# Kernel tuning notes

Hardware: AMD Instinct MI355X
Metric: run time of the kernel (lower is better)

The kernel has to match this reference:

```python
"""Hybrid diffusion / flow-matching backbone block over latent tokens (2 layers).

Inputs:
  x      (BATCH, SEQ, D_MODEL)      noisy latent tokens, flattened grid (row = t // GRID_W, col = t % GRID_W)
  c      (BATCH, D_MODEL)           per-sample conditioning vector (adaLN)
  ctx    (BATCH, CTX_LEN, D_MODEL)  context tokens (un-noised prefix through the same layers)
  c_ctx  (D_MODEL,)                 learned constant conditioning vector for context tokens
  + per-layer weights
Output:
  (BATCH, SEQ, D_MODEL) latent stream after the final RMSNorm.

Layer 0: Conformer convolution module || multi-scale pooling mixer (one combined input
projection, channel groups concatenated into one output projection), then squared-ReLU MLP.
Layer 1: grouped-query attention with QK RMSNorm and 2-D axial rotary positions, latent queries
attend to all context keys + all latent keys in one softmax (128-query blocks), then MLP.
"""
import jax, jax.numpy as jnp
from jax import lax

D_MODEL = 2048
BATCH = 1
SEQ = 8192
DEPTH = 2

GRID_W = 64
CTX_LEN = 256
N_MOD = 6
EPS = 1e-6
D_CONV = D_MODEL // 2
CONV_WIDTH = 31
D_POOL = D_MODEL // 2
POOL_WINDOWS = (2, 4, 8, 16)
N_POOL_GROUPS = len(POOL_WINDOWS)
POOL_GROUP = D_POOL // N_POOL_GROUPS
D_IN0 = 2 * D_CONV + D_POOL
HEAD_DIM = 128
N_HEADS = D_MODEL // HEAD_DIM
N_KV_HEADS = 4
GROUP = N_HEADS // N_KV_HEADS
D_Q = N_HEADS * HEAD_DIM
D_KV = N_KV_HEADS * HEAD_DIM
Q_BLOCK = 128
ROPE_AXIS = HEAD_DIM // 2
ROPE_THETA = 10000.0
ATTN_SCALE = HEAD_DIM ** -0.5
D_FF = 4 * D_MODEL


def _rmsnorm(x, g=None):
    xf = x.astype(jnp.float32)
    y = (xf * lax.rsqrt(jnp.mean(xf * xf, axis=-1, keepdims=True) + EPS)).astype(x.dtype)
    return y if g is None else y * g


def _layernorm(x, g, b):
    xf = x.astype(jnp.float32)
    mu = jnp.mean(xf, axis=-1, keepdims=True)
    var = jnp.mean(jnp.square(xf - mu), axis=-1, keepdims=True)
    return ((xf - mu) * lax.rsqrt(var + EPS)).astype(x.dtype) * g + b


def _adaln(cond, w, b):
    return jnp.split(jax.nn.silu(cond) @ w + b, N_MOD, axis=-1)


def _modulate(h, shift, scale):
    return h * (1 + scale) + shift


def _conformer_conv(a, gate, conv_w, conv_b, ln_g, ln_b):
    u = a * jax.nn.sigmoid(gate)
    u = lax.conv_general_dilated(
        u, conv_w[:, None, :], window_strides=(1,),
        padding=((CONV_WIDTH // 2, CONV_WIDTH // 2),),
        dimension_numbers=("NWC", "WIO", "NWC"),
        feature_group_count=D_CONV) + conv_b
    return jax.nn.silu(_layernorm(u, ln_g, ln_b))


def _pool_mixer(u, pool_w, pool_scale):
    b, n, _ = u.shape
    uf = u.astype(jnp.float32)
    cs = jnp.concatenate([jnp.zeros((b, 1, D_POOL), jnp.float32), jnp.cumsum(uf, axis=1)], axis=1)
    t = jnp.arange(n)
    means = []
    for g, w in enumerate(POOL_WINDOWS):
        lo = jnp.maximum(t - w // 2, 0)
        hi = jnp.minimum(t - w // 2 + w, n)
        cs_g = cs[..., g * POOL_GROUP:(g + 1) * POOL_GROUP]
        cnt = (hi - lo).astype(jnp.float32)[None, :, None]
        means.append((jnp.take(cs_g, hi, axis=1) - jnp.take(cs_g, lo, axis=1)) / cnt)
    d = (jnp.concatenate(means, axis=-1) - uf).astype(u.dtype)
    d = d.reshape(b, n, N_POOL_GROUPS, POOL_GROUP)
    y = jnp.einsum("bngc,gcd->bngd", d, pool_w).reshape(b, n, D_POOL)
    return y * pool_scale


def _conv_pool_mixer(h, in_w, conv_w, conv_b, ln_g, ln_b, pool_w, pool_scale, out_w):
    a, gate, u = jnp.split(h @ in_w, [D_CONV, 2 * D_CONV], axis=-1)
    y = jnp.concatenate([_conformer_conv(a, gate, conv_w, conv_b, ln_g, ln_b),
                         _pool_mixer(u, pool_w, pool_scale)], axis=-1)
    return y @ out_w


def _rope_axis(xa, pos):
    half = ROPE_AXIS // 2
    freqs = ROPE_THETA ** (-jnp.arange(half, dtype=jnp.float32) / half)
    ang = pos[:, None] * freqs[None, :]
    cos = jnp.cos(ang)[None, :, None, :]
    sin = jnp.sin(ang)[None, :, None, :]
    x1 = xa[..., :half].astype(jnp.float32)
    x2 = xa[..., half:].astype(jnp.float32)
    return jnp.concatenate([x1 * cos - x2 * sin, x1 * sin + x2 * cos], axis=-1).astype(xa.dtype)


def _rope_2d(x, pos_row, pos_col):
    return jnp.concatenate([_rope_axis(x[..., :ROPE_AXIS], pos_row),
                            _rope_axis(x[..., ROPE_AXIS:], pos_col)], axis=-1)


def _gqa_block(qb, k, v):
    s = jnp.einsum("bkgqd,bksd->bkgqs", qb, k, preferred_element_type=jnp.float32) * ATTN_SCALE
    p = jax.nn.softmax(s, axis=-1).astype(v.dtype)
    return jnp.einsum("bkgqs,bksd->bkgqd", p, v)


def _attention_mixer(h, hc, pos_row, pos_col, qkv_w, q_norm_g, k_norm_g, out_w, with_ctx_out):
    b, n, _ = h.shape
    nc = hc.shape[1]
    q, k, v = jnp.split(h @ qkv_w, [D_Q, D_Q + D_KV], axis=-1)
    q = _rope_2d(_rmsnorm(q.reshape(b, n, N_HEADS, HEAD_DIM), q_norm_g), pos_row, pos_col)
    k = _rope_2d(_rmsnorm(k.reshape(b, n, N_KV_HEADS, HEAD_DIM), k_norm_g), pos_row, pos_col)
    v = v.reshape(b, n, N_KV_HEADS, HEAD_DIM)
    if with_ctx_out:
        qc, kc, vc = jnp.split(hc @ qkv_w, [D_Q, D_Q + D_KV], axis=-1)
    else:
        kc, vc = jnp.split(hc @ qkv_w[:, D_Q:], [D_KV], axis=-1)
    kc = _rmsnorm(kc.reshape(b, nc, N_KV_HEADS, HEAD_DIM), k_norm_g)
    vc = vc.reshape(b, nc, N_KV_HEADS, HEAD_DIM)
    k_all = jnp.concatenate([kc, k], axis=1).transpose(0, 2, 1, 3)
    v_all = jnp.concatenate([vc, v], axis=1).transpose(0, 2, 1, 3)
    nb = n // Q_BLOCK
    qb = q.reshape(b, nb, Q_BLOCK, N_KV_HEADS, GROUP, HEAD_DIM).transpose(1, 0, 3, 4, 2, 5)
    o = lax.map(lambda blk: _gqa_block(blk, k_all, v_all), qb)
    o = o.transpose(1, 0, 4, 2, 3, 5).reshape(b, n, D_Q)
    y = o @ out_w
    if with_ctx_out:
        qc = _rmsnorm(qc.reshape(b, nc, N_KV_HEADS, GROUP, HEAD_DIM), q_norm_g).transpose(0, 2, 3, 1, 4)
        oc = _gqa_block(qc, kc.transpose(0, 2, 1, 3), vc.transpose(0, 2, 1, 3))
        yc = oc.transpose(0, 3, 1, 2, 4).reshape(b, nc, D_Q) @ out_w
        return y, yc
    return y, None


def _sqrelu_mlp(h, w1, w2):
    return jnp.square(jax.nn.relu(h @ w1)) @ w2


def setup_inputs(seed: int = 0) -> dict:
    key = jax.random.key(seed)
    ks = jax.random.split(key, 32)

    def nrm(k, shape, s):
        return jax.random.normal(k, shape, jnp.float32) * s

    return {
        "x": nrm(ks[0], (BATCH, SEQ, D_MODEL), 1.0),
        "c": nrm(ks[1], (BATCH, D_MODEL), 1.0),
        "ctx": nrm(ks[2], (BATCH, CTX_LEN, D_MODEL), 1.0),
        "c_ctx": nrm(ks[3], (D_MODEL,), 1.0),
        "l0_ada_w": nrm(ks[4], (D_MODEL, N_MOD * D_MODEL), 0.5 * D_MODEL ** -0.5),
        "l0_ada_b": nrm(ks[5], (N_MOD * D_MODEL,), 0.02),
        "l0_in_w": nrm(ks[6], (D_MODEL, D_IN0), D_MODEL ** -0.5),
        "l0_conv_w": nrm(ks[7], (CONV_WIDTH, D_CONV), CONV_WIDTH ** -0.5),
        "l0_conv_b": nrm(ks[8], (D_CONV,), 0.02),
        "l0_conv_ln_g": 1.0 + nrm(ks[9], (D_CONV,), 0.05),
        "l0_conv_ln_b": nrm(ks[10], (D_CONV,), 0.02),
        "l0_pool_w": nrm(ks[11], (N_POOL_GROUPS, POOL_GROUP, POOL_GROUP), POOL_GROUP ** -0.5),
        "l0_pool_scale": 1.0 + nrm(ks[12], (D_POOL,), 0.1),
        "l0_out_w": nrm(ks[13], (D_CONV + D_POOL, D_MODEL), (D_CONV + D_POOL) ** -0.5),
        "l0_mlp_w1": nrm(ks[14], (D_MODEL, D_FF), D_MODEL ** -0.5),
        "l0_mlp_w2": nrm(ks[15], (D_FF, D_MODEL), D_FF ** -0.5),
        "l1_ada_w": nrm(ks[16], (D_MODEL, N_MOD * D_MODEL), 0.5 * D_MODEL ** -0.5),
        "l1_ada_b": nrm(ks[17], (N_MOD * D_MODEL,), 0.02),
        "l1_qkv_w": nrm(ks[18], (D_MODEL, D_Q + 2 * D_KV), D_MODEL ** -0.5),
        "l1_q_norm_g": 1.0 + nrm(ks[19], (HEAD_DIM,), 0.05),
        "l1_k_norm_g": 1.0 + nrm(ks[20], (HEAD_DIM,), 0.05),
        "l1_out_w": nrm(ks[21], (D_Q, D_MODEL), D_Q ** -0.5),
        "l1_mlp_w1": nrm(ks[22], (D_MODEL, D_FF), D_MODEL ** -0.5),
        "l1_mlp_w2": nrm(ks[23], (D_FF, D_MODEL), D_FF ** -0.5),
        "final_g": 1.0 + nrm(ks[24], (D_MODEL,), 0.05),
    }


def reference(x, c, ctx, c_ctx,
              l0_ada_w, l0_ada_b, l0_in_w, l0_conv_w, l0_conv_b, l0_conv_ln_g, l0_conv_ln_b,
              l0_pool_w, l0_pool_scale, l0_out_w, l0_mlp_w1, l0_mlp_w2,
              l1_ada_w, l1_ada_b, l1_qkv_w, l1_q_norm_g, l1_k_norm_g, l1_out_w,
              l1_mlp_w1, l1_mlp_w2, final_g):
    n = x.shape[1]
    rows = n // GRID_W
    pos_row = jnp.repeat(jnp.arange(rows), GRID_W).astype(jnp.float32)
    pos_col = jnp.tile(jnp.arange(GRID_W), rows).astype(jnp.float32)

    layers = (
        (l0_ada_w, l0_ada_b,
         (l0_in_w, l0_conv_w, l0_conv_b, l0_conv_ln_g, l0_conv_ln_b, l0_pool_w, l0_pool_scale, l0_out_w),
         l0_mlp_w1, l0_mlp_w2),
        (l1_ada_w, l1_ada_b,
         (l1_qkv_w, l1_q_norm_g, l1_k_norm_g, l1_out_w),
         l1_mlp_w1, l1_mlp_w2),
    )

    for i in range(DEPTH):
        ada_w, ada_b, mix_p, w1, w2 = layers[i]
        last = i == DEPTH - 1
        sh1, sc1, g1, sh2, sc2, g2 = [m[:, None, :] for m in _adaln(c, ada_w, ada_b)]
        csh1, csc1, cg1, csh2, csc2, cg2 = _adaln(c_ctx, ada_w, ada_b)
        h = _modulate(_rmsnorm(x), sh1, sc1)
        hc = _modulate(_rmsnorm(ctx), csh1, csc1)
        if i % 2 == 0:
            y = _conv_pool_mixer(h, *mix_p)
            yc = None if last else _conv_pool_mixer(hc, *mix_p)
        else:
            y, yc = _attention_mixer(h, hc, pos_row, pos_col, *mix_p, with_ctx_out=not last)
        x = x + g1 * y
        x = x + g2 * _sqrelu_mlp(_modulate(_rmsnorm(x), sh2, sc2), w1, w2)
        if not last:
            ctx = ctx + cg1 * yc
            ctx = ctx + cg2 * _sqrelu_mlp(_modulate(_rmsnorm(ctx), csh2, csc2), w1, w2)

    return _rmsnorm(x, final_g)
```

## Files before the change

kernel.hip:

```cpp
#include <hip/hip_runtime.h>
#include <hip/hip_cooperative_groups.h>
#include <hip/hip_bf16.h>
#include <cstdio>
#include <cstdint>
namespace cg = cooperative_groups;

#define LAS __attribute__((address_space(3)))
typedef unsigned short bf16_t;
typedef short bf16x8 __attribute__((ext_vector_type(8)));
typedef short s16x4 __attribute__((ext_vector_type(4)));
typedef float f32x4 __attribute__((ext_vector_type(4)));
typedef float f32x2 __attribute__((ext_vector_type(2)));
typedef float f32x16 __attribute__((ext_vector_type(16)));
typedef unsigned u32x4 __attribute__((ext_vector_type(4)));
typedef unsigned u32x2 __attribute__((ext_vector_type(2)));

constexpr int DM = 2048, SEQ = 8192, CTX = 256, MT = SEQ + CTX  , DFF = 8192, DIN = 3072;
constexpr int NMODV = 6 * DM;
constexpr float EPS = 1e-6f;

constexpr size_t MiB = 1u << 20;
constexpr size_t WS_MODS = 1 * MiB;
constexpr size_t WS_WIN0 = 2 * MiB, WS_WOUT0 = 14 * MiB, WS_WUP0 = 22 * MiB, WS_WDN0 = 54 * MiB;
constexpr size_t WS_WQKV1 = 86 * MiB, WS_WOUT1 = 98 * MiB, WS_WUP1 = 106 * MiB, WS_WDN1 = 138 * MiB, WS_WPOOL = 170 * MiB;
constexpr size_t WS_XR = 172 * MiB;
constexpr size_t WS_XN = 238 * MiB;
constexpr size_t WS_R = 272 * MiB;
constexpr size_t WS_GLU = WS_R, WS_U = WS_R + 33 * MiB, WS_YC = WS_R + 66 * MiB, WS_D = WS_R + 99 * MiB;
constexpr size_t WS_Q = WS_R, WS_K = WS_R + 32 * MiB, WS_V = WS_R + 41 * MiB, WS_O = WS_R + 50 * MiB;
constexpr size_t WS_QKVRAW = 404 * MiB;
constexpr size_t WS_END = 504 * MiB;

constexpr int LDS_BYTES = 147456;

__device__ __forceinline__ unsigned cvt_pk_bf16(float lo, float hi) { unsigned r; asm volatile("v_cvt_pk_bf16_f32 %0, %1, %2" : "=v"(r) : "v"(lo), "v"(hi)); return r; }
__device__ __forceinline__ float wave_sum(float v) {
#pragma unroll
    for (int o = 1; o < 64; o <<= 1) v += __shfl_xor(v, o);
    return v;
}
__device__ __forceinline__ float sigmoidf_(float g) { return 1.0f / (1.0f + __expf(-g)); }

namespace pg8 {
constexpr int BM = 256, BK = 64, HALF = 128, HTB = HALF * BK * 2, STAGE_BYTES = 8 * HTB, NXCD = 8, WGM = 8;
__host__ __device__ __forceinline__ int lds_byte(int r, int c) { const int st = (r >> 4) * 2 + (c >> 5), rr = r & 15, cc = c & 31, ob = rr * 64 + cc * 2; return st * 1024 + (ob ^ (((ob >> 9) & 1) << 5)); }
__host__ __device__ __forceinline__ void stage_rc(int b, int& R, int& C) { const int st = b / 1024, sb = b % 1024, swz = sb ^ (((sb >> 9) & 1) << 5); R = (st >> 1) * 16 + swz / 64; C = (st & 1) * 32 + (swz % 64) / 2; }
__host__ __device__ __forceinline__ int perm32(int rho) { const int n = rho >> 4, i = rho & 15; return 8 * (i >> 2) + 4 * n + (i & 3); }

struct Unit { int pm, pn; };
struct Gemm { const bf16_t* A; const bf16_t* Bt; int M, N, K, lda, ldb, a_pn_off; };

struct StaticOrder {
    int nM, nN, nwg, G, c;
    __host__ __device__ void init(int M, int N, int G_, int c_) { nM = M / BM; nN = N / BM; nwg = nM * nN; G = G_; c = c_; }
    __host__ __device__ bool next(int i, Unit& u) const {
        const long L = (long)i * G + c; if (L >= nwg) return false;
        int wgid = (int)L; { const int q = nwg / NXCD, r = nwg % NXCD, xcd = wgid % NXCD, off = wgid / NXCD; wgid = (xcd < r ? xcd * (q + 1) : r * (q + 1) + (xcd - r) * q) + off; }
        const int nig = WGM * nN, gid = wgid / nig, fm = gid * WGM, gsz = (nM - fm) < WGM ? (nM - fm) : WGM;
        u.pm = fm + ((wgid % nig) % gsz); u.pn = (wgid % nig) / gsz; return true;
    }
};

typedef f32x4 Acc[2][2][4][2];

template <int ACT, bool HAS_SCALE> struct EpiBf16 {
    static constexpr bool PERM = true;
    bf16_t* O; int ldc; int col_off; const float* scale;
    __device__ __forceinline__ void operator()(const Acc& acc, const Unit& u, int wr, int wc, int fr, int fq) const {
        const int row0 = u.pm * BM + wr * 64 + fr; const int col0 = u.pn * BM + wc * 32 + 8 * fq;
        f32x4 sv[2][2];
        if constexpr (HAS_SCALE) {
#pragma unroll
        for (int bj = 0; bj < 2; ++bj)
#pragma unroll
// ... 280 lines not shown
#define SLOAD(i, k0) do { sr_[i].vs0 = ld8(&Vh[(long)((k0) + sr) * LDK + sc]); sr_[i].vs1 = ld8(&Vh[(long)((k0) + 32 + sr) * LDK + sc]); \
    sr_[i].ks0 = ld8(&Kh[(long)((k0) + sr) * LDK + sc]); sr_[i].ks1 = ld8(&Kh[(long)((k0) + 32 + sr) * LDK + sc]); } while (0)
#define SWRITE(b, i) do { *(bf16x8*)((char*)V_lds + (b) * SHM_V + vst0) = sr_[i].vs0;          \
    *(bf16x8*)((char*)V_lds + (b) * SHM_V + vst1) = sr_[i].vs1; int kc = sc * 2;               \
    *(bf16x8*)((char*)K_lds + (b) * SHM_K + KSWZ(sr, kc)) = sr_[i].ks0;                       \
    *(bf16x8*)((char*)K_lds + (b) * SHM_K + KSWZ(32 + sr, kc)) = sr_[i].ks1; } while (0)
#define SWAIT() asm volatile("s_waitcnt vmcnt(4)" ::: "memory")
#define RESC(a) do { if (__any((a) < 1.f)) { if (hi == 0) al_l[r32] = (a); asm volatile("s_waitcnt lgkmcnt(0)" ::: "memory"); \
    for (int d = 0; d < 4; ++d) for (int r = 0; r < 16; ++r) o[d][r] *= al_l[crow(r, hi)]; } } while (0)
  f32x16 pA0, pA1, pB0, pB1; float mnA, mnB, alA, alB; bf16x8 pa0, pa1, pa2, pa3; const int NT = seq / KVBLK;
  constexpr int SE = 0, SO = 1;
  SLOAD(SE, 0); asm volatile("s_waitcnt vmcnt(0)" ::: "memory"); SWRITE(0, SE); __syncthreads();
  qkt(pA0, pA1, K_lds, qr, r32, hi); partialSM(pA0, pA1, m_reg, mnA, alA);
  SLOAD(SO, KVBLK); if (2 < NT) SLOAD(SE, 2 * KVBLK);
  SWAIT(); SWRITE(1, SO); __syncthreads();
  for (int j = 1; j + 1 < NT; j += 2) {
    SBAR(); qkt(pB0, pB1, (bf16*)((char*)K_lds + SHM_K), qr, r32, hi);
    finishSM(pA0, pA1, alA, l_reg, pa0, pa1, pa2, pa3); SBAR();
    SLOAD(SO, (j + 2) * KVBLK); SBAR();
    pv_d0(o, vb0, pa0, pa1, pa2, pa3); partialSM(pB0, pB1, m_reg, mnB, alB);
    __syncthreads(); SWAIT(); SWRITE(0, SE);
    RESC(alB); __syncthreads();
    SBAR(); qkt(pA0, pA1, K_lds, qr, r32, hi);
    finishSM(pB0, pB1, alB, l_reg, pa0, pa1, pa2, pa3); SBAR();
    if (j + 3 < NT) SLOAD(SE, (j + 3) * KVBLK); SBAR();
    pv_d0(o, vb0 + (int)SHM_V, pa0, pa1, pa2, pa3); partialSM(pA0, pA1, m_reg, mnA, alA);
    __syncthreads(); SWAIT(); SWRITE(1, SO);
    RESC(alA); __syncthreads();
  }
  SBAR(); qkt(pB0, pB1, (bf16*)((char*)K_lds + SHM_K), qr, r32, hi);
  finishSM(pA0, pA1, alA, l_reg, pa0, pa1, pa2, pa3); SBAR();
  pv_d0(o, vb0, pa0, pa1, pa2, pa3); partialSM(pB0, pB1, m_reg, mnB, alB);
  __syncthreads(); RESC(alB);
  finishSM(pB0, pB1, alB, l_reg, pa0, pa1, pa2, pa3); SBAR();
  pv_d0(o, vb0 + (int)SHM_V, pa0, pa1, pa2, pa3);
  if (hi == 0) li_l[r32] = l_reg; asm volatile("s_waitcnt lgkmcnt(0)" ::: "memory");
  float rli[16];
#pragma unroll
  for (int r = 0; r < 16; ++r) rli[r] = __builtin_amdgcn_rcpf(li_l[crow(r, hi)]);
  bf16* Ow = Ob + (long)(wid * QBLK) * LDO;
#pragma unroll
  for (int r = 0; r < 16; ++r) { int orow = crow(r, hi);
    for (int d0 = 0; d0 < 4; ++d0) Ow[(long)orow * LDO + d0 * 32 + r32] = __float2bfloat16(o[d0][r] * rli[r]); }
  __syncthreads();
#undef SLOAD
#undef SWRITE
#undef SWAIT
#undef RESC
}
#undef KSWZ
#undef SBAR
}

__device__ __forceinline__ void transpose_item(const float* W, int K, int N, bf16_t* WT, int glu_perm, LAS float* scr, int item, int lane, const float* colscale = nullptr) {
    const int nblk = N / 32, kb = item / nblk, nb = item % nblk, k0 = 64 * kb, n0 = 32 * nb;
    int r0 = n0;
    if (glu_perm && n0 < 2048) { const int half = n0 >> 10, ch = n0 & 1023; r0 = (ch >> 7) * 256 + half * 128 + (ch & 127); }
    const float csc = colscale ? colscale[n0 + (lane & 31)] : 1.0f;
#pragma unroll 8
    for (int i = 0; i < 32; ++i) { const int kk = 2 * i + (lane >> 5); scr[kk * 33 + (lane & 31)] = W[(size_t)(k0 + kk) * N + n0 + (lane & 31)] * csc; }
    asm volatile("s_waitcnt lgkmcnt(0)" ::: "memory");
    const int c = lane & 7;
#pragma unroll
    for (int j = 0; j < 4; ++j) { const int n = (lane >> 3) + 8 * j; const LAS float* s = scr + (8 * c) * 33 + n;
        u32x4 o; o.x = cvt_pk_bf16(s[0 * 33], s[1 * 33]); o.y = cvt_pk_bf16(s[2 * 33], s[3 * 33]); o.z = cvt_pk_bf16(s[4 * 33], s[5 * 33]); o.w = cvt_pk_bf16(s[6 * 33], s[7 * 33]);
        *(u32x4*)(WT + (size_t)(r0 + n) * K + k0 + 8 * c) = o; }
    asm volatile("s_waitcnt lgkmcnt(0)" ::: "memory");
}

__device__ __forceinline__ void norm_mod_row(const float* xrow, const float* sh, const float* sc, bf16_t* orow, int lane) {
    const f32x4* xr = (const f32x4*)xrow + lane; f32x4 v[8]; float s = 0.f;
#pragma unroll
    for (int j = 0; j < 8; ++j) { v[j] = xr[64 * j]; s += (v[j].x * v[j].x + v[j].y * v[j].y) + (v[j].z * v[j].z + v[j].w * v[j].w); }
    const float rstd = 1.0f / sqrtf(wave_sum(s) * (1.f / DM) + EPS);
    u32x2* o8 = (u32x2*)orow + lane;
#pragma unroll
    for (int j = 0; j < 8; ++j) { const f32x4 a = ((const f32x4*)sc)[lane + 64 * j], b = ((const f32x4*)sh)[lane + 64 * j]; const f32x4 y = v[j] * rstd * (a + 1.0f) + b;
        u32x2 w; w.x = cvt_pk_bf16(y.x, y.y); w.y = cvt_pk_bf16(y.z, y.w); o8[64 * j] = w; }
}

template <int W> __device__ __forceinline__ void pool_chunk(const float* U, bf16_t* Dd, int row0, int seq_lo, int seq_hi, int ch) {
    f32x2 in[W + 7];
#pragma unroll
    for (int i = 0; i < W + 7; ++i) { const int r = row0 - W / 2 + i; const bool ok = (r >= seq_lo) && (r < seq_hi);
        in[i] = ok ? *(const f32x2*)(U + (size_t)r * 1024 + ch) : (f32x2){0.f, 0.f}; }
#pragma unroll
    for (int o = 0; o < 8; ++o) { f32x2 s = {0.f, 0.f};
#pragma unroll
        for (int j = 0; j < W; ++j) s += in[o + j];
        const int t = row0 + o; const int lo = max(t - W / 2, seq_lo), hi = min(t - W / 2 + W, seq_hi); const float inv = 1.0f / (float)(hi - lo);
        const f32x2 d = s * inv - in[o + W / 2];
        *(unsigned*)(Dd + (size_t)t * 1024 + ch) = cvt_pk_bf16(d.x, d.y); }
}

struct Params { const float* in[25]; float* out; unsigned char* ws; };

__global__ void __launch_bounds__(512, 2) fwd_mega(Params p) {
    extern __shared__ __attribute__((aligned(16))) unsigned char lds_raw[];
    cg::grid_group grid = cg::this_grid();
    LAS unsigned char* lds = (LAS unsigned char*)lds_raw;
    const int G = gridDim.x, bx = blockIdx.x;
#define PHASE_BEGIN() int tid = threadIdx.x; asm volatile("" : "+v"(tid)); size_t wz_ = 0; asm volatile("" : "+s"(wz_)); unsigned char* ws = p.ws + wz_; \
    const int lane = tid & 63, wave = __builtin_amdgcn_readfirstlane(tid >> 6); const int gw = bx * 8 + wave, NGW = G * 8; (void)lane; (void)gw; (void)NGW; \
    float* MODS = (float*)(ws + WS_MODS); (void)MODS
#define DEFP(T, name, off) T* name = (T*)(ws + (off))
#define MOD(l, cnd, chunk) (MODS + ((l) * 2 + (cnd)) * NMODV + (chunk) * DM)

    {
        PHASE_BEGIN();
        LAS float* sS = (LAS float*)lds;
        LAS float* red = (LAS float*)(lds + 16384);
        for (int k = tid; k < DM; k += 512) { const float a = p.in[1][k], b = p.in[3][k]; sS[k] = a / (1.0f + expf(-a)); sS[DM + k] = b / (1.0f + expf(-b)); }
        __syncthreads();
        const int cgi = tid & 7, ks = tid >> 3;
        for (int item = bx; item < 768; item += G) {
            const int l = item / 384, col0 = (item % 384) * 32;
            const float* Wa = l ? p.in[16] : p.in[4]; const float* bvec = l ? p.in[17] : p.in[5];
            f32x4 a0 = {0.f, 0.f, 0.f, 0.f}, a1 = {0.f, 0.f, 0.f, 0.f};
            const float* wp = Wa + (size_t)(ks * 32) * NMODV + col0 + cgi * 4;
#pragma unroll 8
            for (int kk = 0; kk < 32; ++kk) { const f32x4 w = *(const f32x4*)(wp + (size_t)kk * NMODV); const float s0 = sS[ks * 32 + kk], s1 = sS[DM + ks * 32 + kk]; a0 += w * s0; a1 += w * s1; }
            *(LAS f32x4*)(red + (ks * 8 + cgi) * 8) = a0; *(LAS f32x4*)(red + (ks * 8 + cgi) * 8 + 4) = a1;
            __syncthreads();
            if (tid < 64) { float s = 0.f;
#pragma unroll 8
                for (int q = 0; q < 64; ++q) s += red[q * 64 + tid];
                const int cnd = (tid >> 2) & 1, colj = (tid >> 3) * 4 + (tid & 3);
                MODS[(l * 2 + cnd) * NMODV + col0 + colj] = s + bvec[col0 + colj]; }
            __syncthreads();
        }
        __syncthreads();
        LAS float* scr = (LAS float*)(lds + wave * 16384);
        constexpr int I_IN = 32 * 96, I_OUT = 32 * 64, I_UP = 32 * 256, I_DN = 128 * 64, I_PW = 4 * 8;
        constexpr int NITEMS = 2 * (I_IN + I_OUT + I_UP + I_DN) + 4 * I_PW;
        for (int it = gw; it < NITEMS; it += NGW) {
            int r = it;
            if (r < I_IN) { transpose_item(p.in[6], DM, DIN, (bf16_t*)(ws + WS_WIN0), 1, scr, r, lane); continue; } r -= I_IN;
            if (r < I_OUT) { transpose_item(p.in[13], DM, DM, (bf16_t*)(ws + WS_WOUT0), 0, scr, r, lane); continue; } r -= I_OUT;
            if (r < I_UP) { transpose_item(p.in[14], DM, DFF, (bf16_t*)(ws + WS_WUP0), 0, scr, r, lane); continue; } r -= I_UP;
            if (r < I_DN) { transpose_item(p.in[15], DFF, DM, (bf16_t*)(ws + WS_WDN0), 0, scr, r, lane); continue; } r -= I_DN;
            if (r < I_IN) { transpose_item(p.in[18], DM, DIN, (bf16_t*)(ws + WS_WQKV1), 0, scr, r, lane); continue; } r -= I_IN;
            if (r < I_OUT) { transpose_item(p.in[21], DM, DM, (bf16_t*)(ws + WS_WOUT1), 0, scr, r, lane); continue; } r -= I_OUT;
            if (r < I_UP) { transpose_item(p.in[22], DM, DFF, (bf16_t*)(ws + WS_WUP1), 0, scr, r, lane); continue; } r -= I_UP;
            if (r < I_DN) { transpose_item(p.in[23], DFF, DM, (bf16_t*)(ws + WS_WDN1), 0, scr, r, lane); continue; } r -= I_DN;
            { const int gidx = r / I_PW; transpose_item(p.in[11] + (size_t)gidx * 65536, 256, 256, (bf16_t*)(ws + WS_WPOOL) + (size_t)gidx * 65536, 0, scr, r % I_PW, lane, p.in[12] + gidx * 256); }
        }
    }
    grid.sync();

    {
        PHASE_BEGIN(); DEFP(bf16_t, XN, WS_XN);
        for (int row = gw; row < MT; row += NGW) {
            const bool isc = row >= SEQ;
            norm_mod_row(isc ? p.in[2] + (size_t)(row - SEQ) * DM : p.in[0] + (size_t)row * DM, MOD(0, isc ? 1 : 0, 0), MOD(0, isc ? 1 : 0, 1), XN + (size_t)row * DM, lane);
        }
    }
    grid.sync();

    {
        PHASE_BEGIN(); DEFP(bf16_t, XN, WS_XN); DEFP(bf16_t, W_IN0, WS_WIN0); DEFP(float, GLU, WS_GLU); DEFP(float, U, WS_U);
        pg8::Gemm g{XN, W_IN0, MT, DIN, DM, DM, DM, 0}; pg8::StaticOrder S; S.init(MT, DIN, G, bx);
        pg8::EpiGlu E{GLU, U};
        pg8::gemm_phase<pg8::EpiGlu, true, true>(lds, g, S, E, tid);
    }
    grid.sync();

    {
        PHASE_BEGIN(); DEFP(float, GLU, WS_GLU); DEFP(float, U, WS_U); DEFP(bf16_t, YC, WS_YC); DEFP(bf16_t, Dd, WS_D);
        const int ch = 2 * tid;
        f32x2 cw[31];
#pragma unroll
        for (int j = 0; j < 31; ++j) cw[j] = *(const f32x2*)(p.in[7] + j * 1024 + ch);
        const f32x2 cb = *(const f32x2*)(p.in[8] + ch), lg = *(const f32x2*)(p.in[9] + ch), lb = *(const f32x2*)(p.in[10] + ch);
        LAS float* red1 = (LAS float*)lds; LAS float* red2 = (LAS float*)(lds + 256);
        for (int chunk = bx; chunk < MT / 8; chunk += G) {
            const int row0 = chunk * 8; const int seq_lo = row0 < SEQ ? 0 : SEQ, seq_hi = row0 < SEQ ? SEQ : MT;
            f32x2 acc[8];
#pragma unroll
            for (int o = 0; o < 8; ++o) acc[o] = cb;
#pragma unroll
            for (int i = 0; i < 38; ++i) { const int r = row0 - 15 + i; const bool ok = (r >= seq_lo) && (r < seq_hi);
                const f32x2 xv = ok ? *(const f32x2*)(GLU + (size_t)r * 1024 + ch) : (f32x2){0.f, 0.f};
#pragma unroll
                for (int o = 0; o < 8; ++o) { const int j = i - o; if (j >= 0 && j < 31) acc[o] += xv * cw[j]; } }
            float s[8];
#pragma unroll
            for (int o = 0; o < 8; ++o) s[o] = wave_sum(acc[o].x + acc[o].y);
            if (lane == 0) {
#pragma unroll
                for (int o = 0; o < 8; ++o) red1[wave * 8 + o] = s[o]; }
            __syncthreads();
#pragma unroll
            for (int o = 0; o < 8; ++o) { float t = 0.f;
#pragma unroll
                for (int w = 0; w < 8; ++w) t += red1[w * 8 + o];
                const float mean = t * (1.f / 1024.f); acc[o] = acc[o] - mean; s[o] = wave_sum(acc[o].x * acc[o].x + acc[o].y * acc[o].y); }
            if (lane == 0) {
#pragma unroll
                for (int o = 0; o < 8; ++o) red2[wave * 8 + o] = s[o]; }
            __syncthreads();
#pragma unroll
            for (int o = 0; o < 8; ++o) { float t = 0.f;
#pragma unroll
                for (int w = 0; w < 8; ++w) t += red2[w * 8 + o];
                const float rstd = 1.0f / sqrtf(t * (1.f / 1024.f) + EPS);
                const f32x2 y = acc[o] * rstd * lg + lb;
                const float y0 = y.x * sigmoidf_(y.x), y1 = y.y * sigmoidf_(y.y);
                *(unsigned*)(YC + (size_t)(row0 + o) * DM + ch) = cvt_pk_bf16(y0, y1); }
            const int pg = wave >> 1;
            if (pg == 0) pool_chunk<2>(U, Dd, row0, seq_lo, seq_hi, ch);
            else if (pg == 1) pool_chunk<4>(U, Dd, row0, seq_lo, seq_hi, ch);
            else if (pg == 2) pool_chunk<8>(U, Dd, row0, seq_lo, seq_hi, ch);
            else pool_chunk<16>(U, Dd, row0, seq_lo, seq_hi, ch);
        }
    }
    grid.sync();

    {
        PHASE_BEGIN(); DEFP(bf16_t, Dd, WS_D); DEFP(bf16_t, W_POOL, WS_WPOOL); DEFP(bf16_t, YC, WS_YC);
        pg8::Gemm g{Dd, W_POOL, MT, 1024, 256, 1024, 256, 256}; pg8::StaticOrder S; S.init(MT, 1024, G, bx);
        pg8::EpiBf16<0, false> E{YC, DM, 1024, nullptr};
        pg8::gemm_phase<pg8::EpiBf16<0, false>, true, true>(lds, g, S, E, tid);
    }
    grid.sync();

    {
        PHASE_BEGIN(); DEFP(bf16_t, YC, WS_YC); DEFP(bf16_t, W_OUT0, WS_WOUT0); DEFP(float, XR, WS_XR);
        pg8::Gemm g{YC, W_OUT0, MT, DM, DM, DM, DM, 0}; pg8::StaticOrder S; S.init(MT, DM, G, bx);
        pg8::EpiRes E{p.in[0], p.in[2], MOD(0, 0, 2), MOD(0, 1, 2), XR};
        pg8::gemm_phase<pg8::EpiRes, true, true>(lds, g, S, E, tid);
    }
    grid.sync();

    {
        PHASE_BEGIN(); DEFP(bf16_t, XN, WS_XN); DEFP(float, XR, WS_XR);
        for (int row = gw; row < MT; row += NGW) {
            const int cnd = row >= SEQ ? 1 : 0;
            norm_mod_row(XR + (size_t)row * DM, MOD(0, cnd, 3), MOD(0, cnd, 4), XN + (size_t)row * DM, lane);
        }
    }
    grid.sync();

    {
        PHASE_BEGIN(); DEFP(bf16_t, XN, WS_XN); DEFP(bf16_t, W_UP0, WS_WUP0); DEFP(bf16_t, H, WS_R);
        pg8::Gemm g{XN, W_UP0, MT, DFF, DM, DM, DM, 0}; pg8::StaticOrder S; S.init(MT, DFF, G, bx);
        pg8::EpiBf16<1, false> E{H, DFF, 0, nullptr};
        pg8::gemm_phase<pg8::EpiBf16<1, false>, true, true>(lds, g, S, E, tid);
    }
    grid.sync();

    {
        PHASE_BEGIN(); DEFP(bf16_t, H, WS_R); DEFP(bf16_t, W_DN0, WS_WDN0); DEFP(float, XR, WS_XR);
        pg8::Gemm g{H, W_DN0, MT, DM, DFF, DFF, DFF, 0}; pg8::StaticOrder S; S.init(MT, DM, G, bx);
        pg8::EpiRes E{XR, XR + (size_t)SEQ * DM, MOD(0, 0, 5), MOD(0, 1, 5), XR};
        pg8::gemm_phase<pg8::EpiRes, true, true>(lds, g, S, E, tid);
    }
    grid.sync();

    {
        PHASE_BEGIN(); DEFP(bf16_t, XN, WS_XN); DEFP(float, XR, WS_XR);
        for (int row = gw; row < MT; row += NGW) {
            const int cnd = row >= SEQ ? 1 : 0;
            norm_mod_row(XR + (size_t)row * DM, MOD(1, cnd, 0), MOD(1, cnd, 1), XN + (size_t)row * DM, lane);
        }
    }
    grid.sync();

    {
        PHASE_BEGIN(); DEFP(bf16_t, XN, WS_XN); DEFP(bf16_t, W_QKV1, WS_WQKV1); DEFP(float, QKVRAW, WS_QKVRAW);
        pg8::Gemm g{XN, W_QKV1, MT, DIN, DM, DM, DM, 0}; pg8::StaticOrder S; S.init(MT, DIN, G, bx);
        pg8::EpiF32 E{QKVRAW, DIN};
        pg8::gemm_phase<pg8::EpiF32, true, true>(lds, g, S, E, tid);
    }
    grid.sync();

    {
        PHASE_BEGIN(); DEFP(float, QKVRAW, WS_QKVRAW); DEFP(bf16_t, Qb, WS_Q); DEFP(bf16_t, Kb, WS_K); DEFP(bf16_t, Vb, WS_V);
        const int ax = lane >> 5, fi = lane & 31, d1 = ax * 64 + fi, d2 = d1 + 32;
        const float freq = exp2f(-(float)fi * (13.287712379549449f / 32.0f));
        const float gq1 = p.in[19][d1], gq2 = p.in[19][d2], gk1 = p.in[20][d1], gk2 = p.in[20][d2];
        for (int row = gw; row < MT; row += NGW) {
            const bool isc = row >= SEQ; const float* src = QKVRAW + (size_t)row * DIN;
            float cs = 1.f, sn = 0.f;
            if (!isc) { const float pos = (float)(ax == 0 ? (row >> 6) : (row & 63)); const float ang = pos * freq; cs = cosf(ang); sn = sinf(ang); }
            const int krow = isc ? row - SEQ : CTX + row;
            if (!isc) {
                for (int h = 0; h < 16; ++h) { const float x1 = src[h * 128 + d1], x2 = src[h * 128 + d2];
                    const float rstd = 1.0f / sqrtf(wave_sum(x1 * x1 + x2 * x2) * (1.f / 128.f) + EPS);
                    const float y1 = x1 * rstd * gq1, y2 = x2 * rstd * gq2;
                    const float o1 = y1 * cs - y2 * sn, o2 = y1 * sn + y2 * cs;
                    const unsigned pk = cvt_pk_bf16(o1, o2);
                    Qb[(size_t)row * DM + h * 128 + d1] = (bf16_t)(pk & 0xffffu); Qb[(size_t)row * DM + h * 128 + d2] = (bf16_t)(pk >> 16); }
            }
            for (int h = 0; h < 4; ++h) { const float x1 = src[2048 + h * 128 + d1], x2 = src[2048 + h * 128 + d2];
                const float rstd = 1.0f / sqrtf(wave_sum(x1 * x1 + x2 * x2) * (1.f / 128.f) + EPS);
                const float y1 = x1 * rstd * gk1, y2 = x2 * rstd * gk2;
                const float o1 = y1 * cs - y2 * sn, o2 = y1 * sn + y2 * cs;
                const unsigned pk = cvt_pk_bf16(o1, o2);
                Kb[(size_t)krow * 512 + h * 128 + d1] = (bf16_t)(pk & 0xffffu); Kb[(size_t)krow * 512 + h * 128 + d2] = (bf16_t)(pk >> 16);
                const unsigned pv = cvt_pk_bf16(src[2560 + h * 128 + d1], src[2560 + h * 128 + d2]);
                Vb[(size_t)krow * 512 + h * 128 + d1] = (bf16_t)(pv & 0xffffu); Vb[(size_t)krow * 512 + h * 128 + d2] = (bf16_t)(pv >> 16); }
        }
    }
    grid.sync();

    {
        PHASE_BEGIN(); DEFP(bf16_t, Qb, WS_Q); DEFP(bf16_t, Kb, WS_K); DEFP(bf16_t, Vb, WS_V); DEFP(bf16_t, Ob, WS_O);
        const int vcu = (G % 8 == 0) ? (bx % 8) * (G / 8) + bx / 8 : bx;
        for (int uidx = vcu; uidx < 16 * 32; uidx += G) {
            const int h = uidx >> 5, qb = uidx & 31, kvh = h >> 2;
            att::attn_dense_body((const att::bf16*)Qb + (size_t)qb * 256 * DM + h * 128, (const att::bf16*)Kb + kvh * 128, (const att::bf16*)Vb + kvh * 128,
                                 (att::bf16*)Ob + (size_t)qb * 256 * DM + h * 128, MT, (char*)lds_raw, tid);
        }
    }
    grid.sync();

    {
        PHASE_BEGIN(); DEFP(bf16_t, Ob, WS_O); DEFP(bf16_t, W_OUT1, WS_WOUT1); DEFP(float, XR, WS_XR);
        pg8::Gemm g{Ob, W_OUT1, SEQ, DM, DM, DM, DM, 0}; pg8::StaticOrder S; S.init(SEQ, DM, G, bx);
        pg8::EpiRes E{XR, XR, MOD(1, 0, 2), MOD(1, 0, 2), XR};
        pg8::gemm_phase<pg8::EpiRes, true, true>(lds, g, S, E, tid);
    }
    grid.sync();

    {
        PHASE_BEGIN(); DEFP(bf16_t, XN, WS_XN); DEFP(float, XR, WS_XR);
        for (int row = gw; row < SEQ; row += NGW) norm_mod_row(XR + (size_t)row * DM, MOD(1, 0, 3), MOD(1, 0, 4), XN + (size_t)row * DM, lane);
    }
    grid.sync();

    {
        PHASE_BEGIN(); DEFP(bf16_t, XN, WS_XN); DEFP(bf16_t, W_UP1, WS_WUP1); DEFP(bf16_t, H, WS_R);
        pg8::Gemm g{XN, W_UP1, SEQ, DFF, DM, DM, DM, 0}; pg8::StaticOrder S; S.init(SEQ, DFF, G, bx);
        pg8::EpiBf16<1, false> E{H, DFF, 0, nullptr};
        pg8::gemm_phase<pg8::EpiBf16<1, false>, true, true>(lds, g, S, E, tid);
    }
    grid.sync();

    {
        PHASE_BEGIN(); DEFP(bf16_t, H, WS_R); DEFP(bf16_t, W_DN1, WS_WDN1); DEFP(float, XR, WS_XR);
        pg8::Gemm g{H, W_DN1, SEQ, DM, DFF, DFF, DFF, 0}; pg8::StaticOrder S; S.init(SEQ, DM, G, bx);
        pg8::EpiRes E{XR, XR, MOD(1, 0, 5), MOD(1, 0, 5), XR};
        pg8::gemm_phase<pg8::EpiRes, true, true>(lds, g, S, E, tid);
    }
    grid.sync();

    {
        PHASE_BEGIN(); DEFP(float, XR, WS_XR);
        for (int row = gw; row < SEQ; row += NGW) {
            const f32x4* xr = (const f32x4*)(XR + (size_t)row * DM) + lane; f32x4 v[8]; float s = 0.f;
#pragma unroll
            for (int j = 0; j < 8; ++j) { v[j] = xr[64 * j]; s += (v[j].x * v[j].x + v[j].y * v[j].y) + (v[j].z * v[j].z + v[j].w * v[j].w); }
            const float rstd = 1.0f / sqrtf(wave_sum(s) * (1.f / DM) + EPS);
            f32x4* o = (f32x4*)(p.out + (size_t)row * DM) + lane;
#pragma unroll
            for (int j = 0; j < 8; ++j) o[64 * j] = v[j] * rstd * ((const f32x4*)p.in[24])[lane + 64 * j];
        }
    }
#undef MOD
}

extern "C" void kernel_launch(void* const* d_in, const int* in_sizes, int n_in, void* d_out, int out_size, void* d_ws, size_t ws_size, hipStream_t stream) {
    static int grid = 0;
    if (grid == 0) {
        if (n_in != 25 || ws_size < WS_END) { fprintf(stderr, "kernel_launch: n_in %d ws %zu (need 25, >= %zu)\n", n_in, ws_size, (size_t)WS_END); }
        int dev = 0, cus = 0, per_cu = 0;
        hipGetDevice(&dev);
        hipDeviceGetAttribute(&cus, hipDeviceAttributeMultiprocessorCount, dev);
        hipFuncSetAttribute((const void*)fwd_mega, hipFuncAttributeMaxDynamicSharedMemorySize, LDS_BYTES);
        hipOccupancyMaxActiveBlocksPerMultiprocessor(&per_cu, (const void*)fwd_mega, 512, LDS_BYTES);
        (void)hipGetLastError();
        if (per_cu < 1) { fprintf(stderr, "kernel_launch: occupancy query says %d blocks per CU\n", per_cu); per_cu = 1; }
        grid = cus;
    }
    Params p{};
    for (int i = 0; i < 25; ++i) p.in[i] = (const float*)d_in[i];
    p.out = (float*)d_out; p.ws = (unsigned char*)d_ws;
    void* args[] = {&p};
    hipError_t e = hipLaunchCooperativeKernel((const void*)fwd_mega, dim3(grid), dim3(512), args, LDS_BYTES, stream);
    if (e != hipSuccess) fprintf(stderr, "cooperative launch failed: %s (grid %d)\n", hipGetErrorString(e), grid);
}
```

Before: 2.892 ms.

## Replace cooperative grid sync with hierarchical per-XCD barrier and vectorize QK-norm/rope and transpose

Swaps every cg grid.sync for a custom two-level barrier: blocks first arrive on a per-XCD counter, then one leader per XCD arrives on a top-level counter, with sleep-based spinning and a timeout escape. The barrier counters live in workspace and are zeroed by a memset before each launch. The QK RMSNorm plus rotary phase is also rewritten to load each row with 4-wide vector loads, reduce over half-waves and pair rotary halves with lane shuffles, and the weight transpose now uses vector loads. The custom barrier aims to cut the cost of global synchronisation across chiplets, but it adds a memset per call and relies on correct fences, and the timeout path could let blocks proceed early.

```diff
diff --git a/kernel.hip b/kernel.hip
--- a/kernel.hip
+++ b/kernel.hip
@@ -20,6 +20,7 @@
 constexpr float EPS = 1e-6f;
 
 constexpr size_t MiB = 1u << 20;
+constexpr size_t WS_BAR = 65536, WS_CTL_BYTES = 262144;
 constexpr size_t WS_MODS = 1 * MiB;
 constexpr size_t WS_WIN0 = 2 * MiB, WS_WOUT0 = 14 * MiB, WS_WUP0 = 22 * MiB, WS_WDN0 = 54 * MiB;
 constexpr size_t WS_WQKV1 = 86 * MiB, WS_WOUT1 = 98 * MiB, WS_WUP1 = 106 * MiB, WS_WDN1 = 138 * MiB, WS_WPOOL = 170 * MiB;
@@ -406,18 +407,83 @@
 #undef SBAR
 }
 
+#define XB_TMO      128
+#define XB_XCNT(j)  (256  + 64 * (j))
+#define XB_XSUB(j)  (1280 + 64 * (j))
+#define XB_XGEN(j)  (2304 + 64 * (j))
+#define XB_TOP      3328
+#define XB_TOPGEN   3392
+#define XCD_BAR_WORDS 3456
+#define XB_SPIN_CAP (1u << 18)
+__device__ __forceinline__ unsigned xb_ld(unsigned* p)              { return __hip_atomic_load(p, __ATOMIC_RELAXED, __HIP_MEMORY_SCOPE_AGENT); }
+__device__ __forceinline__ unsigned xb_add(unsigned* p, unsigned v) { return __hip_atomic_fetch_add(p, v, __ATOMIC_RELAXED, __HIP_MEMORY_SCOPE_AGENT); }
+__device__ __forceinline__ unsigned xb_xcc_id() { return (unsigned)__builtin_amdgcn_s_getreg((3 << 11) | 20) & 0xFu; }
+#define XB_SPIN(cond, bar) do { unsigned _sp = 0; while (cond) { __builtin_amdgcn_s_sleep(1); \
+    if ((++_sp & 255u) == 0u) { if (xb_ld(&(bar)[XB_TMO])) break; if (_sp > XB_SPIN_CAP) { atomicAdd(&(bar)[XB_TMO], 1u); break; } } } } while (0)
+struct XcdBarrier { unsigned* bar; unsigned x; volatile LAS unsigned* st; };
+__device__ __forceinline__ XcdBarrier xcd_barrier_post(unsigned* bar, volatile LAS unsigned* st) {
+    XcdBarrier b; b.bar = bar; b.x = xb_xcc_id(); b.st = st;
+    if (threadIdx.x == 0) (void)xb_add(&bar[XB_XCNT(b.x)], 1u);
+    return b;
+}
+__device__ __forceinline__ void xcd_barrier_complete(unsigned* bar, unsigned x, unsigned& nloc, unsigned& nx) {
+    const unsigned G = gridDim.x * gridDim.y * gridDim.z;
+    unsigned sum, cnt, mine, sp = 0u;
+    for (;;) {
+        sum = 0u; cnt = 0u; mine = 0u;
+#pragma unroll
+        for (unsigned j = 0; j < 16; ++j) { const unsigned c = xb_ld(&bar[XB_XCNT(j)]); sum += c; cnt += (c > 0u) ? 1u : 0u; mine = (j == x) ? c : mine; }
+        if (sum == G) break;
+        __builtin_amdgcn_s_sleep(1);
+        if ((++sp & 255u) == 0u) { if (xb_ld(&bar[XB_TMO])) break; if (sp > XB_SPIN_CAP) { atomicAdd(&bar[XB_TMO], 1u); break; } }
+    }
+    nloc = mine > 0u ? mine : 1u; nx = cnt > 0u ? cnt : 1u;
+}
+__device__ __forceinline__ void xcd_barrier(const XcdBarrier& b) {
+    asm volatile("s_waitcnt vmcnt(0)" ::: "memory");
+    __syncthreads();
+    if (threadIdx.x == 0) {
+        unsigned* bar = b.bar;
+        __builtin_amdgcn_s_waitcnt(0);
+        unsigned nloc = b.st[0], nx = b.st[1];
+        if (nloc == 0u) { xcd_barrier_complete(bar, b.x, nloc, nx); b.st[0] = nloc; b.st[1] = nx; }
+        const unsigned old = xb_add(&bar[XB_XSUB(b.x)], 1u);
+        const unsigned gen = old / nloc;
+        if (old + 1u == (gen + 1u) * nloc) {
+            __builtin_amdgcn_fence(__ATOMIC_RELEASE, "agent");
+            asm volatile("s_waitcnt vmcnt(0)" ::: "memory");
+            const unsigned og = xb_add(&bar[XB_TOP], 1u);
+            const unsigned tg = og / nx;
+            if (og + 1u == (tg + 1u) * nx) xb_add(&bar[XB_TOPGEN], 1u);
+            else XB_SPIN(xb_ld(&bar[XB_TOPGEN]) == tg, bar);
+            __builtin_amdgcn_fence(__ATOMIC_ACQUIRE, "agent");
+            xb_add(&bar[XB_XGEN(b.x)], 1u);
+            asm volatile("s_waitcnt vmcnt(0)" ::: "memory");
+        } else {
+            XB_SPIN(xb_ld(&bar[XB_XGEN(b.x)]) == gen, bar);
+            __builtin_amdgcn_fence(__ATOMIC_ACQUIRE, "agent");
+            asm volatile("s_waitcnt vmcnt(0)" ::: "memory");
+        }
+    }
+    __syncthreads();
+}
+
 __device__ __forceinline__ void transpose_item(const float* W, int K, int N, bf16_t* WT, int glu_perm, LAS float* scr, int item, int lane, const float* colscale = nullptr) {
     const int nblk = N / 32, kb = item / nblk, nb = item % nblk, k0 = 64 * kb, n0 = 32 * nb;
     int r0 = n0;
     if (glu_perm && n0 < 2048) { const int half = n0 >> 10, ch = n0 & 1023; r0 = (ch >> 7) * 256 + half * 128 + (ch & 127); }
-    const float csc = colscale ? colscale[n0 + (lane & 31)] : 1.0f;
-#pragma unroll 8
-    for (int i = 0; i < 32; ++i) { const int kk = 2 * i + (lane >> 5); scr[kk * 33 + (lane & 31)] = W[(size_t)(k0 + kk) * N + n0 + (lane & 31)] * csc; }
+    const int lr = lane >> 3, c4 = (lane & 7) * 4;
+    f32x4 v[8];
+#pragma unroll
+    for (int i = 0; i < 8; ++i) v[i] = *(const f32x4*)(W + (size_t)(k0 + lr + 8 * i) * N + n0 + c4);
+    const f32x4 csc = colscale ? *(const f32x4*)(colscale + n0 + c4) : (f32x4){1.f, 1.f, 1.f, 1.f};
+#pragma unroll
+    for (int i = 0; i < 8; ++i) { LAS float* d = scr + (lr + 8 * i) * 33 + c4; const f32x4 w = v[i] * csc; d[0] = w.x; d[1] = w.y; d[2] = w.z; d[3] = w.w; }
     asm volatile("s_waitcnt lgkmcnt(0)" ::: "memory");
     const int c = lane & 7;
 #pragma unroll
-    for (int j = 0; j < 4; ++j) { const int n = (lane >> 3) + 8 * j; const LAS float* s = scr + (8 * c) * 33 + n;
-        u32x4 o; o.x = cvt_pk_bf16(s[0 * 33], s[1 * 33]); o.y = cvt_pk_bf16(s[2 * 33], s[3 * 33]); o.z = cvt_pk_bf16(s[4 * 33], s[5 * 33]); o.w = cvt_pk_bf16(s[6 * 33], s[7 * 33]);
+    for (int j = 0; j < 4; ++j) { const int n = (lane >> 3) + 8 * j; const LAS float* sp = scr + (8 * c) * 33 + n;
+        u32x4 o; o.x = cvt_pk_bf16(sp[0 * 33], sp[1 * 33]); o.y = cvt_pk_bf16(sp[2 * 33], sp[3 * 33]); o.z = cvt_pk_bf16(sp[4 * 33], sp[5 * 33]); o.w = cvt_pk_bf16(sp[6 * 33], sp[7 * 33]);
         *(u32x4*)(WT + (size_t)(r0 + n) * K + k0 + 8 * c) = o; }
     asm volatile("s_waitcnt lgkmcnt(0)" ::: "memory");
 }
@@ -458,6 +524,11 @@
     const int lane = tid & 63, wave = __builtin_amdgcn_readfirstlane(tid >> 6); const int gw = bx * 8 + wave, NGW = G * 8; (void)lane; (void)gw; (void)NGW; \
     float* MODS = (float*)(ws + WS_MODS); (void)MODS
 #define DEFP(T, name, off) T* name = (T*)(ws + (off))
+    volatile LAS unsigned* MISC = (volatile LAS unsigned*)(lds + 131072 + 320);
+    if (threadIdx.x < 32) MISC[threadIdx.x] = 0u;
+    __syncthreads();
+    const XcdBarrier xbar = xcd_barrier_post((unsigned*)(p.ws + WS_BAR), MISC + 8);
+#define GRID_BAR() xcd_barrier(xbar)
 #define MOD(l, cnd, chunk) (MODS + ((l) * 2 + (cnd)) * NMODV + (chunk) * DM)
 
     {
@@ -509,7 +580,7 @@
             norm_mod_row(isc ? p.in[2] + (size_t)(row - SEQ) * DM : p.in[0] + (size_t)row * DM, MOD(0, isc ? 1 : 0, 0), MOD(0, isc ? 1 : 0, 1), XN + (size_t)row * DM, lane);
         }
     }
-    grid.sync();
+    GRID_BAR();
 
     {
         PHASE_BEGIN(); DEFP(bf16_t, XN, WS_XN); DEFP(bf16_t, W_IN0, WS_WIN0); DEFP(float, GLU, WS_GLU); DEFP(float, U, WS_U);
@@ -517,7 +588,7 @@
         pg8::EpiGlu E{GLU, U};
         pg8::gemm_phase<pg8::EpiGlu, true, true>(lds, g, S, E, tid);
     }
-    grid.sync();
+    GRID_BAR();
 
     {
         PHASE_BEGIN(); DEFP(float, GLU, WS_GLU); DEFP(float, U, WS_U); DEFP(bf16_t, YC, WS_YC); DEFP(bf16_t, Dd, WS_D);
@@ -568,7 +639,7 @@
             else pool_chunk<16>(U, Dd, row0, seq_lo, seq_hi, ch);
         }
     }
-    grid.sync();
+    GRID_BAR();
 
     {
         PHASE_BEGIN(); DEFP(bf16_t, Dd, WS_D); DEFP(bf16_t, W_POOL, WS_WPOOL); DEFP(bf16_t, YC, WS_YC);
@@ -576,7 +647,7 @@
         pg8::EpiBf16<0, false> E{YC, DM, 1024, nullptr};
         pg8::gemm_phase<pg8::EpiBf16<0, false>, true, true>(lds, g, S, E, tid);
     }
-    grid.sync();
+    GRID_BAR();
 
     {
         PHASE_BEGIN(); DEFP(bf16_t, YC, WS_YC); DEFP(bf16_t, W_OUT0, WS_WOUT0); DEFP(float, XR, WS_XR);
@@ -584,7 +655,7 @@
         pg8::EpiRes E{p.in[0], p.in[2], MOD(0, 0, 2), MOD(0, 1, 2), XR};
         pg8::gemm_phase<pg8::EpiRes, true, true>(lds, g, S, E, tid);
     }
-    grid.sync();
+    GRID_BAR();
 
     {
         PHASE_BEGIN(); DEFP(bf16_t, XN, WS_XN); DEFP(float, XR, WS_XR);
@@ -593,7 +664,7 @@
             norm_mod_row(XR + (size_t)row * DM, MOD(0, cnd, 3), MOD(0, cnd, 4), XN + (size_t)row * DM, lane);
         }
     }
-    grid.sync();
+    GRID_BAR();
 
     {
         PHASE_BEGIN(); DEFP(bf16_t, XN, WS_XN); DEFP(bf16_t, W_UP0, WS_WUP0); DEFP(bf16_t, H, WS_R);
@@ -601,7 +672,7 @@
         pg8::EpiBf16<1, false> E{H, DFF, 0, nullptr};
         pg8::gemm_phase<pg8::EpiBf16<1, false>, true, true>(lds, g, S, E, tid);
     }
-    grid.sync();
+    GRID_BAR();
 
     {
         PHASE_BEGIN(); DEFP(bf16_t, H, WS_R); DEFP(bf16_t, W_DN0, WS_WDN0); DEFP(float, XR, WS_XR);
@@ -609,7 +680,7 @@
         pg8::EpiRes E{XR, XR + (size_t)SEQ * DM, MOD(0, 0, 5), MOD(0, 1, 5), XR};
         pg8::gemm_phase<pg8::EpiRes, true, true>(lds, g, S, E, tid);
     }
-    grid.sync();
+    GRID_BAR();
 
     {
         PHASE_BEGIN(); DEFP(bf16_t, XN, WS_XN); DEFP(float, XR, WS_XR);
@@ -618,7 +689,7 @@
             norm_mod_row(XR + (size_t)row * DM, MOD(1, cnd, 0), MOD(1, cnd, 1), XN + (size_t)row * DM, lane);
         }
     }
-    grid.sync();
+    GRID_BAR();
 
     {
         PHASE_BEGIN(); DEFP(bf16_t, XN, WS_XN); DEFP(bf16_t, W_QKV1, WS_WQKV1); DEFP(float, QKVRAW, WS_QKVRAW);
@@ -626,37 +697,45 @@
         pg8::EpiF32 E{QKVRAW, DIN};
         pg8::gemm_phase<pg8::EpiF32, true, true>(lds, g, S, E, tid);
     }
-    grid.sync();
+    GRID_BAR();
 
     {
         PHASE_BEGIN(); DEFP(float, QKVRAW, WS_QKVRAW); DEFP(bf16_t, Qb, WS_Q); DEFP(bf16_t, Kb, WS_K); DEFP(bf16_t, Vb, WS_V);
-        const int ax = lane >> 5, fi = lane & 31, d1 = ax * 64 + fi, d2 = d1 + 32;
-        const float freq = exp2f(-(float)fi * (13.287712379549449f / 32.0f));
-        const float gq1 = p.in[19][d1], gq2 = p.in[19][d2], gk1 = p.in[20][d1], gk2 = p.in[20][d2];
+        const int l31 = lane & 31, hsel = lane >> 5, d0 = 4 * l31, axis = l31 >> 4; const bool second = (l31 & 8) != 0;
+        float freq[4];
+#pragma unroll
+        for (int c = 0; c < 4; ++c) freq[c] = exp2f(-(float)(((d0 & 31) + c)) * (13.287712379549449f / 32.0f));
+        const f32x4 qg = *(const f32x4*)(p.in[19] + d0), kg = *(const f32x4*)(p.in[20] + d0);
         for (int row = gw; row < MT; row += NGW) {
-            const bool isc = row >= SEQ; const float* src = QKVRAW + (size_t)row * DIN;
-            float cs = 1.f, sn = 0.f;
-            if (!isc) { const float pos = (float)(ax == 0 ? (row >> 6) : (row & 63)); const float ang = pos * freq; cs = cosf(ang); sn = sinf(ang); }
+            const bool isc = row >= SEQ; const f32x4* src = (const f32x4*)(QKVRAW + (size_t)row * DIN) + lane;
+            f32x4 v[12];
+#pragma unroll
+            for (int j = 0; j < 12; ++j) v[j] = src[64 * j];
+            f32x4 cs = {1.f, 1.f, 1.f, 1.f}, sn = {0.f, 0.f, 0.f, 0.f};
+            if (!isc) { const float pos = (float)(axis == 0 ? (row >> 6) : (row & 63));
+#pragma unroll
+                for (int c = 0; c < 4; ++c) { const float ang = pos * freq[c]; cs[c] = cosf(ang); sn[c] = sinf(ang); } }
             const int krow = isc ? row - SEQ : CTX + row;
-            if (!isc) {
-                for (int h = 0; h < 16; ++h) { const float x1 = src[h * 128 + d1], x2 = src[h * 128 + d2];
-                    const float rstd = 1.0f / sqrtf(wave_sum(x1 * x1 + x2 * x2) * (1.f / 128.f) + EPS);
-                    const float y1 = x1 * rstd * gq1, y2 = x2 * rstd * gq2;
-                    const float o1 = y1 * cs - y2 * sn, o2 = y1 * sn + y2 * cs;
-                    const unsigned pk = cvt_pk_bf16(o1, o2);
-                    Qb[(size_t)row * DM + h * 128 + d1] = (bf16_t)(pk & 0xffffu); Qb[(size_t)row * DM + h * 128 + d2] = (bf16_t)(pk >> 16); }
+#pragma unroll
+            for (int j = 0; j < 10; ++j) {
+                if (j < 8 && isc) continue;
+                float ss = (v[j].x * v[j].x + v[j].y * v[j].y) + (v[j].z * v[j].z + v[j].w * v[j].w);
+#pragma unroll
+                for (int o = 1; o < 32; o <<= 1) ss += __shfl_xor(ss, o);
+                const float rstd = 1.0f / sqrtf(ss * (1.f / 128.f) + EPS);
+                const f32x4 y = v[j] * rstd * (j < 8 ? qg : kg);
+                f32x4 pr; pr.x = __shfl_xor(y.x, 8); pr.y = __shfl_xor(y.y, 8); pr.z = __shfl_xor(y.z, 8); pr.w = __shfl_xor(y.w, 8);
+                const f32x4 o4 = second ? (pr * sn + y * cs) : (y * cs - pr * sn);
+                u32x2 w; w.x = cvt_pk_bf16(o4.x, o4.y); w.y = cvt_pk_bf16(o4.z, o4.w);
+                if (j < 8) *(u32x2*)(Qb + (size_t)row * DM + (2 * j + hsel) * 128 + d0) = w;
+                else *(u32x2*)(Kb + (size_t)krow * 512 + (2 * (j - 8) + hsel) * 128 + d0) = w;
             }
-            for (int h = 0; h < 4; ++h) { const float x1 = src[2048 + h * 128 + d1], x2 = src[2048 + h * 128 + d2];
-                const float rstd = 1.0f / sqrtf(wave_sum(x1 * x1 + x2 * x2) * (1.f / 128.f) + EPS);
-                const float y1 = x1 * rstd * gk1, y2 = x2 * rstd * gk2;
-                const float o1 = y1 * cs - y2 * sn, o2 = y1 * sn + y2 * cs;
-                const unsigned pk = cvt_pk_bf16(o1, o2);
-                Kb[(size_t)krow * 512 + h * 128 + d1] = (bf16_t)(pk & 0xffffu); Kb[(size_t)krow * 512 + h * 128 + d2] = (bf16_t)(pk >> 16);
-                const unsigned pv = cvt_pk_bf16(src[2560 + h * 128 + d1], src[2560 + h * 128 + d2]);
-                Vb[(size_t)krow * 512 + h * 128 + d1] = (bf16_t)(pv & 0xffffu); Vb[(size_t)krow * 512 + h * 128 + d2] = (bf16_t)(pv >> 16); }
-        }
-    }
-    grid.sync();
+#pragma unroll
+            for (int j = 10; j < 12; ++j) { u32x2 w; w.x = cvt_pk_bf16(v[j].x, v[j].y); w.y = cvt_pk_bf16(v[j].z, v[j].w);
+                *(u32x2*)(Vb + (size_t)krow * 512 + (2 * (j - 10) + hsel) * 128 + d0) = w; }
+        }
+    }
+    GRID_BAR();
 
     {
         PHASE_BEGIN(); DEFP(bf16_t, Qb, WS_Q); DEFP(bf16_t, Kb, WS_K); DEFP(bf16_t, Vb, WS_V); DEFP(bf16_t, Ob, WS_O);
@@ -667,7 +746,7 @@
                                  (att::bf16*)Ob + (size_t)qb * 256 * DM + h * 128, MT, (char*)lds_raw, tid);
         }
     }
-    grid.sync();
+    GRID_BAR();
 
     {
         PHASE_BEGIN(); DEFP(bf16_t, Ob, WS_O); DEFP(bf16_t, W_OUT1, WS_WOUT1); DEFP(float, XR, WS_XR);
@@ -675,13 +754,13 @@
         pg8::EpiRes E{XR, XR, MOD(1, 0, 2), MOD(1, 0, 2), XR};
         pg8::gemm_phase<pg8::EpiRes, true, true>(lds, g, S, E, tid);
     }
-    grid.sync();
+    GRID_BAR();
 
     {
         PHASE_BEGIN(); DEFP(bf16_t, XN, WS_XN); DEFP(float, XR, WS_XR);
         for (int row = gw; row < SEQ; row += NGW) norm_mod_row(XR + (size_t)row * DM, MOD(1, 0, 3), MOD(1, 0, 4), XN + (size_t)row * DM, lane);
     }
-    grid.sync();
+    GRID_BAR();
 
     {
         PHASE_BEGIN(); DEFP(bf16_t, XN, WS_XN); DEFP(bf16_t, W_UP1, WS_WUP1); DEFP(bf16_t, H, WS_R);
@@ -689,7 +768,7 @@
         pg8::EpiBf16<1, false> E{H, DFF, 0, nullptr};
         pg8::gemm_phase<pg8::EpiBf16<1, false>, true, true>(lds, g, S, E, tid);
     }
-    grid.sync();
+    GRID_BAR();
 
     {
         PHASE_BEGIN(); DEFP(bf16_t, H, WS_R); DEFP(bf16_t, W_DN1, WS_WDN1); DEFP(float, XR, WS_XR);
@@ -697,7 +776,7 @@
         pg8::EpiRes E{XR, XR, MOD(1, 0, 5), MOD(1, 0, 5), XR};
         pg8::gemm_phase<pg8::EpiRes, true, true>(lds, g, S, E, tid);
     }
-    grid.sync();
+    GRID_BAR();
 
     {
         PHASE_BEGIN(); DEFP(float, XR, WS_XR);
@@ -712,6 +791,7 @@
         }
     }
 #undef MOD
+#undef GRID_BAR
 }
 
 extern "C" void kernel_launch(void* const* d_in, const int* in_sizes, int n_in, void* d_out, int out_size, void* d_ws, size_t ws_size, hipStream_t stream) {
@@ -727,6 +807,7 @@
         if (per_cu < 1) { fprintf(stderr, "kernel_launch: occupancy query says %d blocks per CU\n", per_cu); per_cu = 1; }
         grid = cus;
     }
+    (void)hipMemsetAsync(d_ws, 0, WS_CTL_BYTES, stream);
     Params p{};
     for (int i = 0; i < 25; ++i) p.in[i] = (const float*)d_in[i];
     p.out = (float*)d_out; p.ws = (unsigned char*)d_ws;
```

Result: faster. 2.451 ms (-15.2%).
